# Optimization experiments

Hardware: AMD Instinct MI355X
Metric: run time of the kernel (lower is better)

Reference implementation:

```python
"""Hybrid bidirectional encoder block: one layer of a trunk that runs two token mixers side by side as parallel head groups (Hymba-style), wrapped in a Conformer-style macaron pair of half-step SwiGLU FFNs. Final RMSNorm at the end.

Per layer:
  x = x + 0.5 * SwiGLU_1(RMSNorm(x))
  h = RMSNorm(x); p = h @ W_in   (one combined projection, columns split between mixers)
  Hyena group (1024 ch, 8 channel groups): centred width-3 depthwise conv, gates x0,x1,v,
      y = x0 * (T(v * x1) + d * (v * x1)), where T is a two-sided implicit long convolution done with FFT.
  GLA group (4 heads, dk=128, dv=256): bidirectional chunked gated linear attention with
      low-rank data-dependent decay (separate forward / backward gates), head RMSNorm, swish output gate.
  x = x + concat(norm(hyena), norm(gla)) @ W_out
  x = x + 0.5 * SwiGLU_2(RMSNorm(x))
out = RMSNorm(x)

Input x: (BATCH, SEQ, D_MODEL) float32. Output: (BATCH, SEQ, D_MODEL).
"""
import math
import jax, jax.numpy as jnp
from jax import lax
import numpy as np

D_MODEL = 2048
BATCH = 1
SEQ = 8192
DEPTH = 1

EPS = 1e-6
D_FF = 5632
HY_WIDTH = 1024
HY_GROUPS = 8
SHORT_CONV = 3
FILTER_EMB = 33
FILTER_HIDDEN = 64
SHORT_DECAY_PCT = 0.3
LONG_DECAY_PCT = 1.5
DECAY_TARGET = 1e-2
GLA_HEADS = 4
GLA_DK = 128
GLA_DV = 256
GLA_KW = GLA_HEADS * GLA_DK
GLA_VW = GLA_HEADS * GLA_DV
GATE_RANK = 16
GATE_TEMP = 16.0
CHUNK = 64
MIX_WIDTH = HY_WIDTH + GLA_VW
IN_COLS = 3 * HY_WIDTH + 2 * GLA_KW + 2 * GLA_VW + 2 * GATE_RANK


F32 = jnp.float32


def rmsnorm(x, g):
    xf = x.astype(F32)
    y = xf * lax.rsqrt(jnp.mean(xf * xf, axis=-1, keepdims=True) + EPS)
    return (y * g.astype(F32)).astype(x.dtype)


def group_rmsnorm(y, g, groups):
    shp = y.shape
    yf = y.astype(F32).reshape(shp[:-1] + (groups, shp[-1] // groups))
    yf = yf * lax.rsqrt(jnp.mean(yf * yf, axis=-1, keepdims=True) + EPS)
    return yf.reshape(shp) * g.astype(F32)


def macaron_half_ffn(x, norm_g, w_gate, w_up, w_down):
    h = rmsnorm(x, norm_g)
    return x + 0.5 * ((jax.nn.silu(h @ w_gate) * (h @ w_up)) @ w_down)


def centred_short_conv(u, w, b):
    L = u.shape[1]
    half = SHORT_CONV // 2
    up = jnp.pad(u, ((0, 0), (half, half), (0, 0)))
    out = b
    for tap in range(SHORT_CONV):
        out = out + up[:, tap:tap + L] * w[tap]
    return out


def hyena_filter(L, w1, b1, f1, w2, b2, f2, w3, b3, f3, w4):
    c = lambda a: a.astype(F32)
    t = jnp.linspace(0.0, 1.0, L, dtype=F32)[:, None]
    bands = (FILTER_EMB - 1) // 2
    freqs = jnp.linspace(1e-4, bands - 1, bands, dtype=F32)[None, :]
    ang = (2.0 * math.pi / L) * jnp.arange(L, dtype=F32)[:, None] * freqs
    z = jnp.concatenate([t, jnp.cos(ang), -jnp.sin(ang)], axis=-1)
    hid = jnp.sin(c(f1) * (z @ c(w1) + c(b1)))
    hid = jnp.sin(c(f2) * (hid @ c(w2) + c(b2)))
    hid = jnp.sin(c(f3) * (hid @ c(w3) + c(b3)))
    h = hid @ c(w4)
    min_decay = math.log(DECAY_TARGET) / LONG_DECAY_PCT
    max_decay = math.log(DECAY_TARGET) / SHORT_DECAY_PCT
    deltas = jnp.abs(jnp.linspace(min_decay, max_decay, HY_WIDTH, dtype=F32))
    window = jnp.exp(-t * deltas[None, :])
    h_fwd = h[:, :HY_WIDTH] * window
    h_bwd = h[:, HY_WIDTH:] * window
    filt = jnp.concatenate([h_fwd, jnp.zeros((1, HY_WIDTH), F32), h_bwd[1:][::-1]], axis=0)
    return filt / jnp.sum(jnp.abs(filt), axis=0, keepdims=True)


def bidir_fft_conv(u, filt):
    L = u.shape[1]
    U = jnp.fft.rfft(u, n=2 * L, axis=1)
    K = jnp.fft.rfft(filt, n=2 * L, axis=0)
    return jnp.fft.irfft(U * K[None], n=2 * L, axis=1)[:, :L]


def hyena_mixer(u, conv_w, conv_b, w1, b1, f1, w2, b2, f2, w3, b3, f3, w4, skip, out_g):
    L = u.shape[1]
    u = centred_short_conv(u, conv_w, conv_b)
    x0, x1, v = jnp.split(u, 3, axis=-1)
    filt = hyena_filter(L, w1, b1, f1, w2, b2, f2, w3, b3, f3, w4)
    z = (v * x1).astype(F32)
    z = bidir_fft_conv(z, filt) + z * skip.astype(F32)
    y = z * x0.astype(F32)
    return group_rmsnorm(y, out_g, HY_GROUPS).astype(u.dtype)


def gla_chunked(q, k, v, g, include_diag):
    B, H, L, dk = q.shape
    dv = v.shape[-1]
    n = L // CHUNK
    rs = lambda a: a.reshape(B, H, n, CHUNK, a.shape[-1])
    q, k, v, g = rs(q), rs(k), rs(v), rs(g)
    b = jnp.cumsum(g, axis=3)
    b_last = b[:, :, :, -1:]
    q_in = q * jnp.exp(b)
    k_in = k * jnp.exp(-b)
    k_st = k * jnp.exp(b_last - b)
    att = jnp.einsum('bhncd,bhnsd->bhncs', q_in, k_in)
    mask = jnp.tril(jnp.ones((CHUNK, CHUNK), dtype=bool), 0 if include_diag else -1)
    att = jnp.where(mask, att, 0.0)
    o_intra = jnp.einsum('bhncs,bhnsv->bhncv', att, v)
    kv = jnp.einsum('bhncd,bhncv->bhndv', k_st, v)
    chunk_decay = jnp.exp(b_last[:, :, :, 0])

    def step(S, inp):
        q_c, dec_c, kv_c = inp
        o = jnp.einsum('bhcd,bhdv->bhcv', q_c, S)
        S = dec_c[..., None] * S + kv_c
        return S, o

    xs = (jnp.moveaxis(q_in, 2, 0), jnp.moveaxis(chunk_decay, 2, 0), jnp.moveaxis(kv, 2, 0))
    _, o_inter = lax.scan(step, jnp.zeros((B, H, dk, dv), F32), xs)
    o = o_intra + jnp.moveaxis(o_inter, 0, 2)
    return o.reshape(B, H, L, dv)


def gla_mixer(q, k, v, r, lr_f, lr_b, w_a2_f, b_a_f, w_a2_b, b_a_b, out_g):
    B, L, _ = q.shape
    heads = lambda a, d: a.astype(F32).reshape(B, L, GLA_HEADS, d).transpose(0, 2, 1, 3)
    g_f = jax.nn.log_sigmoid((lr_f @ w_a2_f + b_a_f).astype(F32)) / GATE_TEMP
    g_b = jax.nn.log_sigmoid((lr_b @ w_a2_b + b_a_b).astype(F32)) / GATE_TEMP
    qh = heads(q, GLA_DK) * (GLA_DK ** -0.5)
    kh = heads(k, GLA_DK)
    vh = heads(v, GLA_DV)
    gf = heads(g_f, GLA_DK)
    gb = heads(g_b, GLA_DK)
    flip = lambda a: a[:, :, ::-1]
    o_f = gla_chunked(qh, kh, vh, gf, True)
    o_b = flip(gla_chunked(flip(qh), flip(kh), flip(vh), flip(gb), False))
    o = (o_f + o_b).transpose(0, 2, 1, 3).reshape(B, L, GLA_VW)
    o = group_rmsnorm(o, out_g, GLA_HEADS)
    return (o * jax.nn.silu(r.astype(F32))).astype(q.dtype)


def setup_inputs(seed: int = 0) -> dict:
    key = jax.random.key(seed)
    ks = jax.random.split(key, 40)
    ctr = [0]

    def nxt():
        ctr[0] += 1
        return ks[ctr[0] - 1]

    def nrm(shape, scale):
        return scale * jax.random.normal(nxt(), shape, F32)

    def gain(shape):
        return 1.0 + 0.01 * jax.random.normal(nxt(), shape, F32)

    Dp = DEPTH
    return {
        'x': jax.random.normal(nxt(), (BATCH, SEQ, D_MODEL), F32),
        'ffn1_norm': gain((Dp, D_MODEL)),
        'ffn1_w_gate': nrm((Dp, D_MODEL, D_FF), D_MODEL ** -0.5),
        'ffn1_w_up': nrm((Dp, D_MODEL, D_FF), D_MODEL ** -0.5),
        'ffn1_w_down': nrm((Dp, D_FF, D_MODEL), D_FF ** -0.5),
        'mix_norm': gain((Dp, D_MODEL)),
        'w_in': nrm((Dp, D_MODEL, IN_COLS), D_MODEL ** -0.5),
        'hy_conv_w': nrm((Dp, SHORT_CONV, 3 * HY_WIDTH), SHORT_CONV ** -0.5),
        'hy_conv_b': nrm((Dp, 3 * HY_WIDTH), 0.02),
        'flt_w1': nrm((Dp, FILTER_EMB, FILTER_HIDDEN), FILTER_EMB ** -0.5),
        'flt_b1': nrm((Dp, FILTER_HIDDEN), 0.02),
        'flt_f1': gain((Dp, FILTER_HIDDEN)),
        'flt_w2': nrm((Dp, FILTER_HIDDEN, FILTER_HIDDEN), FILTER_HIDDEN ** -0.5),
        'flt_b2': nrm((Dp, FILTER_HIDDEN), 0.02),
        'flt_f2': gain((Dp, FILTER_HIDDEN)),
        'flt_w3': nrm((Dp, FILTER_HIDDEN, FILTER_HIDDEN), FILTER_HIDDEN ** -0.5),
        'flt_b3': nrm((Dp, FILTER_HIDDEN), 0.02),
        'flt_f3': gain((Dp, FILTER_HIDDEN)),
        'flt_w4': nrm((Dp, FILTER_HIDDEN, 2 * HY_WIDTH), FILTER_HIDDEN ** -0.5),
        'hy_skip': nrm((Dp, HY_WIDTH), 1.0),
        'hy_out_norm': gain((Dp, HY_WIDTH)),
        'gla_w_a2_f': nrm((Dp, GATE_RANK, GLA_KW), GATE_RANK ** -0.5),
        'gla_b_a_f': nrm((Dp, GLA_KW), 0.1),
        'gla_w_a2_b': nrm((Dp, GATE_RANK, GLA_KW), GATE_RANK ** -0.5),
        'gla_b_a_b': nrm((Dp, GLA_KW), 0.1),
        'gla_out_norm': gain((Dp, GLA_VW)),
        'w_out': nrm((Dp, MIX_WIDTH, D_MODEL), MIX_WIDTH ** -0.5),
        'ffn2_norm': gain((Dp, D_MODEL)),
        'ffn2_w_gate': nrm((Dp, D_MODEL, D_FF), D_MODEL ** -0.5),
        'ffn2_w_up': nrm((Dp, D_MODEL, D_FF), D_MODEL ** -0.5),
        'ffn2_w_down': nrm((Dp, D_FF, D_MODEL), D_FF ** -0.5),
        'final_norm': gain((D_MODEL,)),
    }


def reference(x, ffn1_norm, ffn1_w_gate, ffn1_w_up, ffn1_w_down, mix_norm, w_in,
              hy_conv_w, hy_conv_b, flt_w1, flt_b1, flt_f1, flt_w2, flt_b2, flt_f2,
              flt_w3, flt_b3, flt_f3, flt_w4, hy_skip, hy_out_norm,
              gla_w_a2_f, gla_b_a_f, gla_w_a2_b, gla_b_a_b, gla_out_norm, w_out,
              ffn2_norm, ffn2_w_gate, ffn2_w_up, ffn2_w_down, final_norm):
    split_sizes = [3 * HY_WIDTH, GLA_KW, GLA_KW, GLA_VW, GLA_VW, GATE_RANK, GATE_RANK]
    split_idx = [int(i) for i in np.cumsum(split_sizes)[:-1]]
    for l in range(DEPTH):
        x = macaron_half_ffn(x, ffn1_norm[l], ffn1_w_gate[l], ffn1_w_up[l], ffn1_w_down[l])
        h = rmsnorm(x, mix_norm[l])
        p = h @ w_in[l]
        p_hy, q, k, v, r, lr_f, lr_b = jnp.split(p, split_idx, axis=-1)
        y_hy = hyena_mixer(p_hy, hy_conv_w[l], hy_conv_b[l],
                           flt_w1[l], flt_b1[l], flt_f1[l], flt_w2[l], flt_b2[l], flt_f2[l],
                           flt_w3[l], flt_b3[l], flt_f3[l], flt_w4[l], hy_skip[l], hy_out_norm[l])
        y_gla = gla_mixer(q, k, v, r, lr_f, lr_b, gla_w_a2_f[l], gla_b_a_f[l],
                          gla_w_a2_b[l], gla_b_a_b[l], gla_out_norm[l])
        x = x + jnp.concatenate([y_hy, y_gla], axis=-1) @ w_out[l]
        x = macaron_half_ffn(x, ffn2_norm[l], ffn2_w_gate[l], ffn2_w_up[l], ffn2_w_down[l])
    return rmsnorm(x, final_norm)
```

## Files before the change

kernel.hip:

```cpp
#include <hip/hip_runtime.h>
#include <hip/hip_cooperative_groups.h>
#include <cstdio>
#include <cstdint>
namespace cg = cooperative_groups;

namespace pg8 {
#define PG8_LAS __attribute__((address_space(3)))
typedef unsigned short bf16_t;
typedef short bf16x8 __attribute__((ext_vector_type(8)));
typedef float f32x4 __attribute__((ext_vector_type(4)));
typedef unsigned u32x4 __attribute__((ext_vector_type(4)));
constexpr int BM = 256, BK = 64, HALF = 128, HTB = HALF * BK * 2  , STAGE_BYTES = 8 * HTB, NXCD = 8, WGM = 8;

__host__ __device__ __forceinline__ int lds_byte(int r, int c) { const int st = (r >> 4) * 2 + (c >> 5), rr = r & 15, cc = c & 31, ob = rr * 64 + cc * 2; return st * 1024 + (ob ^ (((ob >> 9) & 1) << 5)); }
__host__ __device__ __forceinline__ void stage_rc(int b, int& R, int& C) { const int st = b / 1024, sb = b % 1024, swz = sb ^ (((sb >> 9) & 1) << 5); R = (st >> 1) * 16 + swz / 64; C = (st & 1) * 32 + (swz % 64) / 2; }
__host__ __device__ __forceinline__ int perm32(int rho) { const int n = rho >> 4, i = rho & 15; return 8 * (i >> 2) + 4 * n + (i & 3); }

struct Unit { int pm, pn; };
struct Gemm { const bf16_t* A; const bf16_t* Bt; int M, N, K; };

struct StaticOrder {
    int nM, nN, nwg, G, c;
    __host__ __device__ void init(int M, int N, int G_, int c_) { nM = M / BM; nN = N / BM; nwg = nM * nN; G = G_; c = c_; }
    __host__ __device__ bool next(int i, Unit& u) const {
// ... 17 lines not shown
    __device__ __forceinline__ void operator()(const f32x4 (&acc)[2][2][4][2], const Unit& u, int wr, int wc, int fr, int fq) const {
        const int row0 = u.pm * BM + wr * 64 + fr, col0 = u.pn * 128 + wc * 32 + 8 * fq;
#pragma unroll
        for (int ai = 0; ai < 2; ++ai)
#pragma unroll
            for (int m = 0; m < 4; ++m) {
                const int row = row0 + ai * HALF + m * 16; const float rs = rstd_of(rowss[row]);
                float v[8];
#pragma unroll
                for (int n = 0; n < 2; ++n)
#pragma unroll
                    for (int j = 0; j < 4; ++j) v[n * 4 + j] = silu_f(acc[ai][0][m][n][j] * rs) * (acc[ai][1][m][n][j] * rs);
                u32x4 w; w.x = cvt_pk_bf16(v[0], v[1]); w.y = cvt_pk_bf16(v[2], v[3]); w.z = cvt_pk_bf16(v[4], v[5]); w.w = cvt_pk_bf16(v[6], v[7]);
                *(u32x4*)(O + (size_t)row * ldc + col0) = w;
            }
    }
};
struct EpiResid {
    static constexpr bool PERM = false, AFTER_DRAIN = false;
    const float* base; const bf16_t* base16; bf16_t* ob; float* rowss; float scale;
    __device__ __forceinline__ void operator()(const f32x4 (&acc)[2][2][4][2], const Unit& u, int wr, int wc, int fr, int fq) const {
        const int row0 = u.pm * BM + wr * 64 + fr, col0 = u.pn * BM + wc * 32 + 4 * fq;
#pragma unroll
        for (int ai = 0; ai < 2; ++ai)
#pragma unroll
            for (int m = 0; m < 4; ++m) {
                const int row = row0 + ai * HALF + m * 16; float ss = 0.f;
#pragma unroll
                for (int bj = 0; bj < 2; ++bj)
#pragma unroll
                    for (int n = 0; n < 2; ++n) {
                        const size_t off = (size_t)row * 2048 + col0 + bj * HALF + n * 16;
                        f32x4 b;
                        if (base) b = __builtin_nontemporal_load((const f32x4*)(base + off));
                        else { const u32x2 r = *(const u32x2*)(base16 + off); b = (f32x4){__builtin_bit_cast(float, r.x << 16), __builtin_bit_cast(float, r.x & 0xffff0000u), __builtin_bit_cast(float, r.y << 16), __builtin_bit_cast(float, r.y & 0xffff0000u)}; }
                        const f32x4 v = b + acc[ai][bj][m][n] * scale;
                        { u32x2 w; w.x = cvt_pk_bf16(v[0], v[1]); w.y = cvt_pk_bf16(v[2], v[3]); *(u32x2*)(ob + off) = w; }
                        ss += (v[0] * v[0] + v[1] * v[1]) + (v[2] * v[2] + v[3] * v[3]);
                    }
                ss += __shfl_xor(ss, 16); ss += __shfl_xor(ss, 32);
                if (rowss && fq == 0) atomicAdd(rowss + row, ss);
            }
    }
};
struct EpiP {
    static constexpr bool PERM = true, AFTER_DRAIN = false;
    bf16_t* phy; bf16_t* pr; const float* rowss;
    __device__ __forceinline__ void operator()(const f32x4 (&acc)[2][2][4][2], const Unit& u, int wr, int wc, int fr, int fq) const {
        const int row0 = u.pm * BM + wr * 64 + fr;
        bf16_t* O; int ldc, colt;
        if (u.pn < 12) { O = phy; ldc = 3072; colt = u.pn * BM; } else { O = pr; ldc = 3072; colt = (u.pn - 12) * BM; }
        const int col0 = colt + wc * 32 + 8 * fq;
#pragma unroll
        for (int ai = 0; ai < 2; ++ai)
#pragma unroll
            for (int m = 0; m < 4; ++m) {
                const int row = row0 + ai * HALF + m * 16; const float rs = rstd_of(rowss[row]);
#pragma unroll
                for (int bj = 0; bj < 2; ++bj) {
                    const f32x4 v0 = acc[ai][bj][m][0] * rs, v1 = acc[ai][bj][m][1] * rs;
                    u32x4 w; w.x = cvt_pk_bf16(v0[0], v0[1]); w.y = cvt_pk_bf16(v0[2], v0[3]); w.z = cvt_pk_bf16(v1[0], v1[1]); w.w = cvt_pk_bf16(v1[2], v1[3]);
                    *(u32x4*)(O + (size_t)row * ldc + col0 + bj * HALF) = w;
                }
            }
    }
};

// ... 36 lines not shown
#pragma unroll
                for (int bj = 0; bj < 2; ++bj)
#pragma unroll
                    for (int n = 0; n < 2; ++n) {
                        const size_t off = (size_t)row * 2048 + col0 + bj * HALF + n * 16;
                        const u32x2 r = *(const u32x2*)(base16 + off);
                        const f32x4 v = (f32x4){__builtin_bit_cast(float, r.x << 16), __builtin_bit_cast(float, r.x & 0xffff0000u), __builtin_bit_cast(float, r.y << 16), __builtin_bit_cast(float, r.y & 0xffff0000u)} + acc[ai][bj][m][n] * scale;
                        acc[ai][bj][m][n] = v; ss += (v[0] * v[0] + v[1] * v[1]) + (v[2] * v[2] + v[3] * v[3]);
                    }
                ss += __shfl_xor(ss, 16); ss += __shfl_xor(ss, 32);
                if (fq == 0) atomicAdd(rowss + row, ss);
            }
        asm volatile("s_waitcnt vmcnt(0)" ::: "memory");
        __syncthreads();
        if (threadIdx.x == 0) {
            unsigned* c = cnt + 64 * u.pm;
            __builtin_amdgcn_fence(__ATOMIC_RELEASE, "agent"); asm volatile("s_waitcnt vmcnt(0)" ::: "memory");
            __hip_atomic_fetch_add(c, 1u, __ATOMIC_RELAXED, __HIP_MEMORY_SCOPE_AGENT);
            unsigned spins = 0;
            while (__hip_atomic_load(c, __ATOMIC_RELAXED, __HIP_MEMORY_SCOPE_AGENT) < 8u) { __builtin_amdgcn_s_sleep(2); if (++spins > (1u << 22)) break; }
            __builtin_amdgcn_fence(__ATOMIC_ACQUIRE, "agent"); asm volatile("s_waitcnt vmcnt(0)" ::: "memory");
        }
        __syncthreads();
#pragma unroll
        for (int ai = 0; ai < 2; ++ai)
#pragma unroll
            for (int m = 0; m < 4; ++m) {
                const int row = row0 + ai * HALF + m * 16; const float rs = rstd_of(__hip_atomic_load(rowss + row, __ATOMIC_RELAXED, __HIP_MEMORY_SCOPE_AGENT));
#pragma unroll
                for (int bj = 0; bj < 2; ++bj)
#pragma unroll
                    for (int n = 0; n < 2; ++n) {
                        const int col = col0 + bj * HALF + n * 16; const f32x4 gg = *(const f32x4*)(g + col);
                        __builtin_nontemporal_store(acc[ai][bj][m][n] * rs * gg, (f32x4*)(out + (size_t)row * 2048 + col));
                    }
            }
    }
};
template <class Epi, class Sched, bool ALIGN_EPI = false, bool SP2 = false>
__device__ __forceinline__ void gemm_phase(PG8_LAS unsigned char* lds, const Gemm g, const Sched& S, const Epi& E) {
    int tid_ = threadIdx.x; asm volatile("" : "+v"(tid_));
    const int tid = tid_, wid = __builtin_amdgcn_readfirstlane(tid >> 6), lane = tid & 63, wr = wid >> 2, wc = wid & 3, fr = lane & 15, fq = lane >> 4;
    const int K = g.K, nt = K / BK;
    unsigned voffA[2], voffB[2];
#pragma unroll
    for (int i = 0; i < 2; ++i) { int R, C; stage_rc(tid * 16 + i * 8192, R, C); const int Rb = Epi::PERM ? ((R & ~31) + perm32(R & 31)) : R;
        voffA[i] = (unsigned)(R * K + C) * 2u; voffB[i] = (unsigned)(Rb * K + C) * 2u; }
    const size_t kstep = (size_t)(BK * 2);
    const size_t hstep = (size_t)HALF * K * 2;
    const size_t tstep = 2 * hstep;
    const unsigned ldsw = (unsigned)wid * 1024u;
    const int aoff = lds_byte(wr * 64 + fr, fq * 8), boff = lds_byte(wc * 32 + fr, fq * 8);
#define PG8_SA(b, h) (((b) * 2 + (h)) * HTB)
#define PG8_SB(b, h) ((4 + (b) * 2 + (h)) * HTB)
#define PG8_STAGE(bufoff, gbase, voff) do { _Pragma("unroll") for (int _i = 0; _i < 2; ++_i) \
        __builtin_amdgcn_global_load_lds((const unsigned*)((const char*)(gbase) + (voff)[_i]), (PG8_LAS unsigned*)(lds + (bufoff) + ldsw + _i * 8192), 16, 0, 0); } while (0)
#define PG8_LDA(dst, b, h) do { _Pragma("unroll") for (int m = 0; m < 4; ++m) _Pragma("unroll") for (int k = 0; k < 2; ++k) dst[m][k] = *(const PG8_LAS bf16x8*)(lds + PG8_SA(b, h) + aoff + m * 2048 + k * 1024); } while (0)
#define PG8_LDB(dst, b, h) do { _Pragma("unroll") for (int n = 0; n < 2; ++n) _Pragma("unroll") for (int k = 0; k < 2; ++k) dst[n][k] = *(const PG8_LAS bf16x8*)(lds + PG8_SB(b, h) + boff + n * 2048 + k * 1024); } while (0)
#define PG8_MMA(ai, bj, At, Bt) do { __builtin_amdgcn_s_setprio(1); _Pragma("unroll") for (int m = 0; m < 4; ++m) _Pragma("unroll") for (int n = 0; n < 2; ++n) _Pragma("unroll") for (int k = 0; k < 2; ++k) \
        acc[ai][bj][m][n] = __builtin_amdgcn_mfma_f32_16x16x32_bf16(Bt[n][k], At[m][k], acc[ai][bj][m][n], 0, 0, 0); __builtin_amdgcn_s_setprio(0); } while (0)
#define PG8_WAIT_V(n) asm volatile("s_waitcnt vmcnt(" #n ")" ::: "memory")
#define PG8_WAIT_L(n) asm volatile("s_waitcnt lgkmcnt(" #n ")" ::: "memory")
#define PG8_BAR __builtin_amdgcn_s_barrier()
#define PG8_SCHED __builtin_amdgcn_sched_barrier(0)
    Unit cur, nxt; int ui = 0;
    if (!S.next(0, cur)) return;
    f32x4 acc[2][2][4][2];
// ... 174 lines not shown
__device__ __forceinline__ void convert_dn(const float* wd, unsigned char* ws, LAS unsigned char* lds, int gw, int ngw, int lane, int wave) {
    LAS float* scr = (LAS float*)(lds + wave * 8448); bf16_t* WDN = (bf16_t*)(ws + WS_WDN);
#pragma unroll 1
    for (int it = gw; it < IT_FF; it += ngw) transpose_item(wd, FF, DM, WDN, 0, nullptr, scr, it, lane);
}
__device__ __forceinline__ void convert_tail1(const Params& p, LAS unsigned char* lds, int gw, int ngw, int lane, int wave) {
    LAS float* scr = (LAS float*)(lds + wave * 8448); unsigned char* ws = p.ws;
    constexpr int IT_IN = (DM / 64) * (NIN / 32), IT_OUT = (DM / 64) * (DM / 32);
#pragma unroll 1
    for (int it = gw; it < IT_FF + IT_IN + IT_OUT; it += ngw) {
        if (it < IT_FF) transpose_item(p.in[4], FF, DM, (bf16_t*)(ws + WS_WDN), 0, nullptr, scr, it, lane);
        else if (it < IT_FF + IT_IN) transpose_item(p.in[6], DM, NIN, (bf16_t*)(ws + WS_WIN), 0, p.in[5], scr, it - IT_FF, lane);
        else transpose_item(p.in[26], DM, DM, (bf16_t*)(ws + WS_WOUT), 0, nullptr, scr, it - IT_FF - IT_IN, lane);
    }
}
__device__ __forceinline__ void hid_pass(const Params& p, LAS float* sm, const LAS float* WL, int pos0, int tid) {
    const float* b1 = p.in[10]; const float* f1 = p.in[11]; const float* b2 = p.in[13]; const float* f2 = p.in[14]; const float* b3 = p.in[16]; const float* f3 = p.in[17];
    bf16_t* hidx = (bf16_t*)(p.ws + WS_HID);
    const int pp = tid >> 6, j = tid & 63, pos = pos0 + pp;
    LAS float* Z = sm; LAS float* H1 = sm + 512; LAS float* H2 = sm + 1024;
    const LAS float* w1 = WL; const LAS float* w2 = WL + 33 * 64; const LAS float* w3 = w2 + 64 * 64;
    if (j < 33) {
        float z;
        if (j == 0) z = (float)pos / 8191.0f;
        else {
            const int b = (j - 1) & 15; const float fj = 1e-4f + (float)b * ((15.0f - 1e-4f) / 15.0f);
            const double r = (double)pos * (double)fj * (1.0 / 8192.0); const float fr = (float)(r - floor(r));
            float s, c; sincospif(2.0f * fr, &s, &c);
            z = (j <= 16) ? c : -s;
        }
        Z[pp * 40 + j] = z;
    }
    __syncthreads();
    float a = b1[j];
#pragma unroll 11
    for (int f = 0; f < 33; ++f) a += Z[pp * 40 + f] * w1[f * 64 + j];
    H1[pp * 64 + j] = sinf(f1[j] * a);
    __syncthreads();
    a = b2[j];
#pragma unroll 16
    for (int k = 0; k < 64; ++k) a += H1[pp * 64 + k] * w2[k * 64 + j];
    H2[pp * 64 + j] = sinf(f2[j] * a);
    __syncthreads();
    a = b3[j];
#pragma unroll 16
    for (int k = 0; k < 64; ++k) a += H2[pp * 64 + k] * w3[k * 64 + j];
    { const float h3 = sinf(f3[j] * a); const unsigned hi = f2bf(h3); bf16_t* hr = hidx + (size_t)pos * 256 + j; hr[0] = (bf16_t)hi; hr[64] = (bf16_t)f2bf(h3 - bf2f(hi)); hr[128] = (bf16_t)hi; hr[192] = 0; }
}
__device__ __forceinline__ void phase0(const Params& p, LAS unsigned char* lds, int tid, int lane, int wave, int mask) {
    const int G = gridDim.x, gw = blockIdx.x * 8 + wave, ngw = G * 8;
    unsigned char* ws = p.ws;
    if (mask & 1) convert_gu(p.in[2], p.in[3], p.in[1], ws, lds, gw, ngw, lane, wave);
    const int gt = blockIdx.x * NT + tid, ngt = G * NT;
    {
      float* rs = (float*)(ws + WS_ROWSS) + L; for (int i = gt; i < 3 * L; i += ngt) rs[i] = 0.f; }
    { const float* w4 = p.in[18]; bf16_t* tx = (bf16_t*)(ws + WS_W4T);
      for (int i = gt; i < 2048 * 64; i += ngt) { const int c = i >> 6, k = i & 63; const float v = w4[k * 2048 + c]; const unsigned hi = f2bf(v); bf16_t* tr = tx + (size_t)c * 256 + k; tr[0] = (bf16_t)hi; tr[64] = (bf16_t)hi; tr[128] = (bf16_t)f2bf(v - bf2f(hi)); tr[192] = 0; } }
    if (mask & 4) {
        const float* x = p.in[0]; bf16_t* xb = (bf16_t*)(ws + WS_XB); float* rs = (float*)(ws + WS_ROWSS);
#pragma unroll 1
        for (int m = gw; m < L; m += ngw) {
            const f32x4* xr = (const f32x4*)(x + (size_t)m * DM) + lane; u32x2* o = (u32x2*)(xb + (size_t)m * DM) + lane; float s = 0.f;
#pragma unroll
            for (int j = 0; j < 8; ++j) { const f32x4 v = __builtin_nontemporal_load(xr + 64 * j); s += (v[0] * v[0] + v[1] * v[1]) + (v[2] * v[2] + v[3] * v[3]);
                u32x2 w; w.x = pk2(v[0], v[1]); w.y = pk2(v[2], v[3]); o[64 * j] = w; }
            s = wave_sum(s); if (lane == 0) rs[m] = s;
        }
    }
    __syncthreads();
    if (mask & 8) { LAS float* WL = (LAS float*)lds + 2048;
      for (int i = tid; i < 33 * 64; i += NT) WL[i] = p.in[9][i];
      for (int i = tid; i < 64 * 64; i += NT) { WL[33 * 64 + i] = p.in[12][i]; WL[33 * 64 + 64 * 64 + i] = p.in[15][i]; }
      __syncthreads();
#pragma unroll 1
      for (int ps = blockIdx.x; ps < L / 8; ps += G) { hid_pass(p, (LAS float*)lds, WL, ps * 8, tid); __syncthreads(); } }
}

__device__ __forceinline__ void convT_fetch(const bf16_t* phy, int tile, int tid, u32x4 (&rw)[4]) {
    const int t0 = (tile >> 4) * 64, c0 = (tile & 15) * 64;
#pragma unroll
    for (int k = 0; k < 4; ++k) { const int idx = tid + NT * k; rw[k] = (u32x4){0u, 0u, 0u, 0u};
        if (idx < 3 * 66 * 8) { const int s = idx / 528, r = (idx % 528) >> 3, c8 = (idx & 7) * 8, tt = t0 - 1 + r;
            if (tt >= 0 && tt < L) rw[k] = __builtin_nontemporal_load((const u32x4*)(phy + (size_t)tt * PHY_LD + s * HYW + c0 + c8)); } }
}
__device__ __forceinline__ void convT_tile(const Params& p, LAS unsigned char* lds, int tile, int tid, const u32x4 (&rw)[4]) {
    bf16_t* zT = (bf16_t*)(p.ws + WS_ZT); bf16_t* x0T = (bf16_t*)(p.ws + WS_X0T);
    const float* cw = p.in[7]; const float* cb = p.in[8];
    LAS float* zt = (LAS float*)lds; LAS float* xt = zt + 64 * 65;
    LAS bf16_t* raw = (LAS bf16_t*)(lds + 33280);
    const int t0 = (tile >> 4) * 64, c0 = (tile & 15) * 64;
#pragma unroll
    for (int k = 0; k < 4; ++k) { const int idx = tid + NT * k; if (idx < 3 * 66 * 8) { const int s = idx / 528, r = (idx % 528) >> 3, c8 = (idx & 7) * 8; *(LAS u32x4*)(raw + (s * 66 + r) * 64 + c8) = rw[k]; } }
    const int c = tid & 63, tg = tid >> 6;
    float w[3][3], b[3];
#pragma unroll
    for (int s = 0; s < 3; ++s) { const int col = s * HYW + c0 + c; b[s] = cb[col];
#pragma unroll
        for (int tap = 0; tap < 3; ++tap) w[s][tap] = cw[tap * 3 * HYW + col]; }
    __syncthreads();
#pragma unroll
    for (int i = 0; i < 8; ++i) {
        const int tl = tg * 8 + i; float u[3];
#pragma unroll
        for (int s = 0; s < 3; ++s) { float a = b[s];
#pragma unroll
            for (int tap = 0; tap < 3; ++tap) a += w[s][tap] * bf2f(raw[(s * 66 + tl + tap) * 64 + c]);
            u[s] = a; }
        zt[c * 65 + tl] = u[2] * u[1]; xt[c * 65 + tl] = u[0];
    }
    __syncthreads();
    { const int t = tid & 63, cg8 = tid >> 6;
#pragma unroll
      for (int i = 0; i < 8; ++i) { const int cc = cg8 * 8 + i; zT[(size_t)(c0 + cc) * L + t0 + t] = (bf16_t)f2bf(zt[cc * 65 + t]); x0T[(size_t)(c0 + cc) * L + t0 + t] = (bf16_t)f2bf(xt[cc * 65 + t]); } }
    __syncthreads();
}

// ... 70 lines not shown
#pragma unroll
        for (int mt = 0; mt < 8; ++mt) { acc[mt][0] = (f32x4){0.f, 0.f, 0.f, 0.f}; acc[mt][1] = (f32x4){0.f, 0.f, 0.f, 0.f}; }
#pragma unroll
        for (int ks = 0; ks < 2; ++ks) {
            const bf16x8 b0 = ldfrag(vT, 72, v0, 32 * ks, lane), b1 = ldfrag(vT, 72, v0 + 16, 32 * ks, lane);
#pragma unroll
            for (int mt = 0; mt < 8; ++mt) { const bf16x8 a = ldfrag(kstT + dr * 128 * 72, 72, 16 * mt, 32 * ks, lane);
                acc[mt][0] = __builtin_amdgcn_mfma_f32_16x16x32_bf16(a, b0, acc[mt][0], 0, 0, 0);
                acc[mt][1] = __builtin_amdgcn_mfma_f32_16x16x32_bf16(a, b1, acc[mt][1], 0, 0, 0); }
        }
        bf16_t* S = ST + ((size_t)(dr * 4 + h) * 128 + n) * 32768;
#pragma unroll
        for (int mt = 0; mt < 8; ++mt)
#pragma unroll
            for (int nt = 0; nt < 2; ++nt) { u32x2 w; w.x = pk2(acc[mt][nt][0], acc[mt][nt][1]); w.y = pk2(acc[mt][nt][2], acc[mt][nt][3]);
                *(u32x2*)(S + (size_t)(v0 + 16 * nt + (lane & 15)) * 128 + 16 * mt + 4 * q4) = w; }
    }
    __syncthreads();
}

#ifndef REP_FA
#define REP_FA 0
#endif
#ifndef REP_FB
#define REP_FB 0
#endif
__device__ __forceinline__ void lr_task(const Params& p, LAS unsigned char* lds, int task, int tid, int lane, int wave) {
    const bf16_t* xb = (const bf16_t*)(p.ws + WS_XB); const bf16_t* wt = (const bf16_t*)(p.ws + WS_WIN) + (size_t)NING * DM;
    const float* rowss1 = (const float*)(p.ws + WS_ROWSS) + L; float* lr = (float*)(p.ws + WS_LR);
    const int mt = wave >> 2, nt = (wave >> 1) & 1, kh = wave & 1, fr = lane & 15, q4 = lane >> 4, t0 = task * 32;
    const bf16_t* ap = xb + (size_t)(t0 + 16 * mt + fr) * DM + kh * 1024 + 8 * q4; const bf16_t* bp = wt + (size_t)(16 * nt + fr) * DM + kh * 1024 + 8 * q4;
    f32x4 acc = (f32x4){0.f, 0.f, 0.f, 0.f};
#pragma unroll 1
    for (int kb = 0; kb < 4; ++kb) { bf16x8 a[8], b[8];
#pragma unroll
        for (int u = 0; u < 8; ++u) { a[u] = *(const bf16x8*)(ap + (kb * 8 + u) * 32); b[u] = *(const bf16x8*)(bp + (kb * 8 + u) * 32); }
#pragma unroll
        for (int u = 0; u < 8; ++u) acc = __builtin_amdgcn_mfma_f32_16x16x32_bf16(a[u], b[u], acc, 0, 0, 0); }
    LAS f32x4* ex = (LAS f32x4*)lds;
    if (kh) ex[(wave >> 1) * 64 + lane] = acc;
    __syncthreads();
    if (!kh) { const f32x4 o = ex[(wave >> 1) * 64 + lane];
#pragma unroll
        for (int r = 0; r < 4; ++r) { const int t = t0 + 16 * mt + 4 * q4 + r; lr[(size_t)t * 32 + 16 * nt + fr] = (acc[r] + o[r]) * pg8::rstd_of(rowss1[t]); } }
    __syncthreads();
}
__device__ __forceinline__ c2 cmul(c2 a, c2 b) { return mk2(a.x * b.x - a.y * b.y, a.x * b.y + a.y * b.x); }
__device__ __forceinline__ c2 twid(int m) { const float r = (float)m * (1.0f / 16384.0f); return mk2(__builtin_amdgcn_cosf(r), -__builtin_amdgcn_sinf(r)); }
__device__ __forceinline__ c2 cmulc(c2 a, c2 b) { return mk2(a.x * b.x + a.y * b.y, a.y * b.x - a.x * b.y); }
#define XI(i) ((i) + ((i) >> 5))
constexpr int XPAD_BYTES = (FN + FN / 32) * 8;
__constant__ const float C16c[8] = {1.f, 0.9238795325112867f, 0.7071067811865476f, 0.3826834323650898f, 0.f, -0.3826834323650898f, -0.7071067811865476f, -0.9238795325112867f};
__constant__ const float C16s[8] = {0.f, 0.3826834323650898f, 0.7071067811865476f, 0.9238795325112867f, 1.f, 0.9238795325112867f, 0.7071067811865476f, 0.3826834323650898f};
template <int R, bool INV, int UNR> __device__ __forceinline__ void fft_pass(LAS c2* X, int lo, int tid) {
    constexpr int RAD = 1 << R;
    const int stride = 1 << lo, ls = lo + R - 1;
    int tt = tid; asm volatile("" : "+v"(tt));
#pragma unroll 1
    for (int g = tt; g < FN / RAD; g += NT) {
        const int j0 = g & (stride - 1), i = ((g - j0) << R) + j0;
        c2 e[RAD];
#pragma unroll
        for (int q = 0; q < RAD; ++q) e[q] = X[XI(i + q * stride)];
#pragma unroll
        for (int t = 0; t < R; ++t) {
            const int Hq = INV ? (1 << t) : (RAD >> (t + 1));
            const c2 base = twid(j0 << (INV ? (13 - lo - t) : (13 - ls + t)));
#pragma unroll
            for (int bf = 0; bf < RAD / 2; ++bf) {
                const int qm = bf & (Hq - 1), q = ((bf - qm) << 1) + qm, k16 = qm * (8 / Hq);
                const c2 w = (k16 == 0) ? base : cmul(base, mk2(C16c[k16], -C16s[k16]));
// ... 3 lines not shown
        }
#pragma unroll
        for (int q = 0; q < RAD; ++q) X[XI(i + q * stride)] = e[q];
    }
    __syncthreads();
}
__device__ __forceinline__ void fft_dif(LAS c2* X, int tid) { fft_pass<4, false, 2>(X, 10, tid); fft_pass<4, false, 2>(X, 6, tid); fft_pass<4, false, 2>(X, 2, tid); fft_pass<2, false, 4>(X, 0, tid); }
__device__ __forceinline__ void fft_dit_inv(LAS c2* X, int tid) { fft_pass<2, true, 4>(X, 0, tid); fft_pass<4, true, 2>(X, 2, tid); fft_pass<4, true, 2>(X, 6, tid); fft_pass<4, true, 2>(X, 10, tid); }
__device__ __forceinline__ int br14(int x) { return (int)(__brev((unsigned)x) >> 18); }
__device__ __forceinline__ float block_sum(float v, LAS float* red, int tid, int lane, int wave) {
    v = wave_sum(v); __syncthreads(); if (lane == 0) red[wave] = v; __syncthreads();
    float s = 0.f;
#pragma unroll
    for (int i = 0; i < 8; ++i) s += red[i];
    return s;
}
__device__ __forceinline__ void hyena_fft_pair(const Params& p, LAS unsigned char* lds, int pair, int tid, int lane, int wave) {
    const int c = pair * 2;
    const float* skip = p.in[19];
    bf16_t* zT = (bf16_t*)(p.ws + WS_ZT); const bf16_t* x0T = (const bf16_t*)(p.ws + WS_X0T);
    f32x4* SK = (f32x4*)(p.ws + WS_SK) + (size_t)blockIdx.x * SK_STRIDE;
    LAS c2* X = (LAS c2*)lds; LAS float* red = (LAS float*)(lds + XPAD_BYTES);
    const float dmin = -3.0701134573253945f, dmax = -15.350567286626973f;
    const float del0 = fabsf(dmin + (float)c * ((dmax - dmin) / 1023.0f)), del1 = fabsf(dmin + (float)(c + 1) * ((dmax - dmin) / 1023.0f));
    float n0 = 0.f, n1 = 0.f, inv0 = 0.f, inv1 = 0.f;
#pragma unroll 1
    for (int rb = 0; rb <= REP_FB; ++rb) {
    n0 = 0.f; n1 = 0.f;
    {
        const bf16_t* ff = (const bf16_t*)p.out + (size_t)c * L; const bf16_t* fb = (const bf16_t*)p.out + (size_t)(HYW + c) * L;
#pragma unroll 1
        for (int ub = 0; ub < 2; ++ub) { float f0[8], f1[8], g0[8], g1[8];
#pragma unroll
            for (int u = 0; u < 8; ++u) { const int i = tid + NT * (ub * 8 + u); f0[u] = bf2f(__builtin_nontemporal_load(ff + i)); f1[u] = bf2f(__builtin_nontemporal_load(ff + L + i)); g0[u] = bf2f(__builtin_nontemporal_load(fb + i)); g1[u] = bf2f(__builtin_nontemporal_load(fb + L + i)); }
#pragma unroll
            for (int u = 0; u < 8; ++u) { const int i = tid + NT * (ub * 8 + u);
                X[XI(i)] = mk2(f0[u], f1[u]); n0 += fabsf(f0[u]); n1 += fabsf(f1[u]);
                if (i >= 1) { X[XI(FN - i)] = mk2(g0[u], g1[u]); n0 += fabsf(g0[u]); n1 += fabsf(g1[u]); } } }
    }
    if (tid == 0) X[XI(L)] = mk2(0.f, 0.f);
    inv0 = 1.0f / block_sum(n0, red, tid, lane, wave); inv1 = 1.0f / block_sum(n1, red, tid, lane, wave);
    __syncthreads();
    fft_dif(X, tid);
#pragma unroll 2
    for (int m = tid; m < FN / 2; m += NT) { const int pp = 2 * m, k = br14(pp), pm = br14((FN - k) & (FN - 1)); const c2 F = X[XI(pp)], Fm = X[XI(pm)];
        SK[m] = (f32x4){0.5f * (F.x + Fm.x), 0.5f * (F.y - Fm.y), 0.5f * (F.y + Fm.y), -0.5f * (F.x - Fm.x)}; }
    if (tid == 0) { const c2 F = X[XI(1)]; SK[FN / 2] = (f32x4){F.x, 0.f, F.y, 0.f}; }
    __syncthreads();
    }
    { float za[16], zb[16];
#pragma unroll
      for (int u = 0; u < 16; ++u) { za[u] = bf2f(zT[(size_t)c * L + tid + NT * u]); zb[u] = bf2f(zT[(size_t)(c + 1) * L + tid + NT * u]); }
#pragma unroll
      for (int u = 0; u < 16; ++u) { X[XI(tid + NT * u)] = mk2(za[u], zb[u]); X[XI(L + tid + NT * u)] = mk2(0.f, 0.f); } }
    __syncthreads();
    fft_dif(X, tid);
#pragma unroll 2
    for (int m = tid; m < FN / 2; m += NT) {
        const int pp = 2 * m, k = br14(pp); const f32x4 kk = SK[m]; const c2 K1 = mk2(kk[0], kk[1]), K2 = mk2(kk[2], kk[3]);
        if (k == 0) { const c2 F = X[XI(0)]; X[XI(0)] = mk2(F.x * K1.x, F.y * K2.x);
            const f32x4 kh = SK[FN / 2]; const c2 F1 = X[XI(1)]; X[XI(1)] = mk2(F1.x * kh[0], F1.y * kh[2]); }
        else { const int pm = br14(FN - k); const c2 F = X[XI(pp)], Fm = X[XI(pm)];
            const c2 Z1 = mk2(0.5f * (F.x + Fm.x), 0.5f * (F.y - Fm.y)), Z2 = mk2(0.5f * (F.y + Fm.y), -0.5f * (F.x - Fm.x));
            const c2 A = cmul(Z1, K1), B = cmul(Z2, K2);
            X[XI(pp)] = mk2(A.x - B.y, A.y + B.x); X[XI(pm)] = mk2(A.x + B.y, -A.y + B.x); }
    }
    __syncthreads();
    fft_dit_inv(X, tid);
    const float sk0 = skip[c], sk1 = skip[c + 1], sc = 1.0f / (float)FN;
#pragma unroll 1
    for (int ub = 0; ub < 2; ++ub) { float z0[8], z1[8], x0[8], x1[8];
#pragma unroll
        for (int u = 0; u < 8; ++u) { const int i = tid + NT * (ub * 8 + u); const size_t o0 = (size_t)c * L + i, o1 = (size_t)(c + 1) * L + i; z0[u] = bf2f(zT[o0]); z1[u] = bf2f(zT[o1]); x0[u] = bf2f(__builtin_nontemporal_load(x0T + o0)); x1[u] = bf2f(__builtin_nontemporal_load(x0T + o1)); }
#pragma unroll
        for (int u = 0; u < 8; ++u) { const int i = tid + NT * (ub * 8 + u); const size_t o0 = (size_t)c * L + i, o1 = (size_t)(c + 1) * L + i; const c2 y = X[XI(i)];
            zT[o0] = (bf16_t)f2bf((y.x * sc * inv0 + sk0 * z0[u]) * x0[u]); zT[o1] = (bf16_t)f2bf((y.y * sc * inv1 + sk1 * z1[u]) * x1[u]); } }
    __syncthreads();
}
__device__ __forceinline__ void gla_scan(const Params& p, int tid) {
    unsigned* ST = (unsigned*)(p.ws + WS_ST); const float* dec = (const float*)(p.ws + WS_DEC);
    const int gt = blockIdx.x * NT + tid, ngt = gridDim.x * NT;
#pragma unroll 1
    for (int e = gt; e < 8 * 16384; e += ngt) {
        const int dh = e >> 14, idx = e & 16383, dir = dh >> 2, h = dh & 3, d = (2 * idx) & 127;
        unsigned* base = ST + (size_t)dh * 128 * 16384 + idx;
        const float* db = dec + ((size_t)dir * 128 * 4 + h) * 128 + d;
        float s0 = 0.f, s1 = 0.f;
#pragma unroll 1
        for (int nb = 0; nb < 128; nb += 16) {
            unsigned kv[16]; c2 dc[16];
#pragma unroll
            for (int u = 0; u < 16; ++u) { const int n = dir ? 127 - (nb + u) : nb + u; kv[u] = __builtin_nontemporal_load(base + (size_t)n * 16384); dc[u] = *(const c2*)(db + (size_t)n * 512); }
#pragma unroll
            for (int u = 0; u < 16; ++u) { const int n = dir ? 127 - (nb + u) : nb + u; base[(size_t)n * 16384] = pk2(s0, s1);
                s0 = dc[u].x * s0 + bf2f(kv[u] & 0xffffu); s1 = dc[u].y * s1 + bf2f(kv[u] >> 16); }
        }
    }
}

__device__ __forceinline__ void gla_out_item(const Params& p, LAS unsigned char* lds, int item, int tid, int lane, int wave) {
    const int h = item & 3, n = item >> 2, t0 = n * 64;
    const bf16_t* pr = (const bf16_t*)(p.ws + WS_PR); const bf16_t* ST = (const bf16_t*)(p.ws + WS_ST); bf16_t* mix = (bf16_t*)(p.ws + WS_MIX);
    const float* og = p.in[25];
    LAS bf16_t* qin = (LAS bf16_t*)lds;
    LAS bf16_t* kin = (LAS bf16_t*)(lds + 34816);
    LAS bf16_t* vT = (LAS bf16_t*)(lds + 69632);
    LAS bf16_t* P = (LAS bf16_t*)(lds + 106496);
    LAS float* lrs = (LAS float*)(lds + 115712); LAS float* tot = (LAS float*)(lds + 123904); LAS float* red = (LAS float*)(lds + 125952);
    gla_stage(pr, (const float*)(p.ws + WS_LR), t0, h, lrs, vT, tid);
    const int d = tid & 127, dir = (tid >> 7) & 1, half = tid >> 8;
    GateW gw; gate_load(p, dir, h, d, gw);
    const bf16_t* qp = pr + (size_t)t0 * PR_LD + PR_Q + h * 128 + d;
    unsigned short kr[8], qr[8];
#pragma unroll
    for (int u = 0; u < 8; ++u) { const int q = half * 32 + u, t = dir ? 63 - q : q; qr[u] = qp[(size_t)t * PR_LD]; kr[u] = qp[(size_t)t * PR_LD + (PR_K - PR_Q)]; }
    __syncthreads();
    float sum = 0.f;
#pragma unroll 4
    for (int s = 0; s < 32; ++s) { const int q = half * 32 + s, t = dir ? 63 - q : q; sum += gate_eval(gw, lrs + t * 32 + dir * 16); }
    tot[(dir * 2 + half) * 128 + d] = sum;
    __syncthreads();
    {
        float b = half ? tot[(dir * 2 + 0) * 128 + d] : 0.f;
#pragma unroll 1
        for (int sg = 0; sg < 4; ++sg) {
// ... 12 lines not shown
    const int q4 = lane >> 4, fr = lane & 15;
#pragma unroll 1
    for (int ti = 0; ti < 2; ++ti) {
        const int id = wave * 2 + ti, tt = id >> 2, st = id & 3;
        f32x4 af = (f32x4){0.f, 0.f, 0.f, 0.f}, ab = (f32x4){0.f, 0.f, 0.f, 0.f};
        if (tt >= st) {
#pragma unroll
            for (int ks = 0; ks < 4; ++ks) af = __builtin_amdgcn_mfma_f32_16x16x32_bf16(ldfrag(qin, 136, 16 * tt, 32 * ks, lane), ldfrag(kin, 136, 16 * st, 32 * ks, lane), af, 0, 0, 0); }
        if (tt <= st) {
#pragma unroll
            for (int ks = 0; ks < 4; ++ks) ab = __builtin_amdgcn_mfma_f32_16x16x32_bf16(ldfrag(qin + 64 * 136, 136, 16 * tt, 32 * ks, lane), ldfrag(kin + 64 * 136, 136, 16 * st, 32 * ks, lane), ab, 0, 0, 0); }
#pragma unroll
        for (int r = 0; r < 4; ++r) { const int t = 16 * tt + 4 * q4 + r, s = 16 * st + fr; P[t * 72 + s] = (bf16_t)f2bf(t >= s ? af[r] : ab[r]); }
    }
    __syncthreads();
    f32x4 acc[2][4];
#pragma unroll
    for (int mt = 0; mt < 2; ++mt)
#pragma unroll
        for (int nt = 0; nt < 4; ++nt) acc[mt][nt] = (f32x4){0.f, 0.f, 0.f, 0.f};
    const int v0 = wave * 32;
#pragma unroll
    for (int ks = 0; ks < 2; ++ks) {
        const bf16x8 a0 = ldfrag(vT, 72, v0, 32 * ks, lane), a1 = ldfrag(vT, 72, v0 + 16, 32 * ks, lane);
#pragma unroll
        for (int nt = 0; nt < 4; ++nt) { const bf16x8 b = ldfrag(P, 72, 16 * nt, 32 * ks, lane);
            acc[0][nt] = __builtin_amdgcn_mfma_f32_16x16x32_bf16(a0, b, acc[0][nt], 0, 0, 0); acc[1][nt] = __builtin_amdgcn_mfma_f32_16x16x32_bf16(a1, b, acc[1][nt], 0, 0, 0); }
    }
#pragma unroll 1
    for (int dr = 0; dr < 2; ++dr) {
        const bf16_t* S = ST + ((size_t)(dr * 4 + h) * 128 + n) * 32768;
        bf16x8 sa[4][2];
#pragma unroll
        for (int ks = 0; ks < 4; ++ks) { sa[ks][0] = __builtin_nontemporal_load((const bf16x8*)(S + (size_t)(v0 + fr) * 128 + 32 * ks + 8 * q4)); sa[ks][1] = __builtin_nontemporal_load((const bf16x8*)(S + (size_t)(v0 + 16 + fr) * 128 + 32 * ks + 8 * q4)); }
#pragma unroll
        for (int ks = 0; ks < 4; ++ks)
#pragma unroll
            for (int nt = 0; nt < 4; ++nt) { const bf16x8 b = ldfrag(qin + dr * 64 * 136, 136, 16 * nt, 32 * ks, lane);
                acc[0][nt] = __builtin_amdgcn_mfma_f32_16x16x32_bf16(sa[ks][0], b, acc[0][nt], 0, 0, 0); acc[1][nt] = __builtin_amdgcn_mfma_f32_16x16x32_bf16(sa[ks][1], b, acc[1][nt], 0, 0, 0); }
    }
#pragma unroll
    for (int nt = 0; nt < 4; ++nt) { float ss = 0.f;
#pragma unroll
        for (int mt = 0; mt < 2; ++mt) ss += (acc[mt][nt][0] * acc[mt][nt][0] + acc[mt][nt][1] * acc[mt][nt][1]) + (acc[mt][nt][2] * acc[mt][nt][2] + acc[mt][nt][3] * acc[mt][nt][3]);
        ss += __shfl_xor(ss, 16); ss += __shfl_xor(ss, 32);
        if (q4 == 0) red[wave * 64 + 16 * nt + fr] = ss; }
    __syncthreads();
#pragma unroll
    for (int nt = 0; nt < 4; ++nt) { const int t = 16 * nt + fr; float ss = 0.f;
#pragma unroll
        for (int w = 0; w < 8; ++w) ss += red[w * 64 + t];
        const float rs = rsqrtf(ss * (1.0f / 256.0f) + 1e-6f);
#pragma unroll
        for (int mt = 0; mt < 2; ++mt) { const int v = v0 + 16 * mt + 4 * q4; const f32x4 g = *(const f32x4*)(og + h * 256 + v);
            const u32x2 rw = *(const u32x2*)(pr + (size_t)(t0 + t) * PR_LD + PR_R + h * 256 + v);
            const float r0 = bf2f(rw.x & 0xffffu), r1 = bf2f(rw.x >> 16), r2 = bf2f(rw.y & 0xffffu), r3 = bf2f(rw.y >> 16);
            u32x2 w; w.x = pk2(acc[mt][nt][0] * rs * g[0] * silu_f(r0), acc[mt][nt][1] * rs * g[1] * silu_f(r1));
            w.y = pk2(acc[mt][nt][2] * rs * g[2] * silu_f(r2), acc[mt][nt][3] * rs * g[3] * silu_f(r3));
            *(u32x2*)(mix + (size_t)(t0 + t) * DM + HYW + h * 256 + v) = w; }
    }
    __syncthreads();
}
__device__ __forceinline__ void hynorm_tile(const Params& p, LAS unsigned char* lds, int tile, int tid) {
    const bf16_t* yT = (const bf16_t*)(p.ws + WS_ZT); bf16_t* mix = (bf16_t*)(p.ws + WS_MIX); const float* og = p.in[20];
    LAS float* yt = (LAS float*)lds; LAS float* red = yt + 128 * 65;
    const int g = tile & 7, t0 = (tile >> 3) * 64, c0 = g * 128;
    { const int t = tid & 63, cg8 = tid >> 6; float ss = 0.f;
#pragma unroll
      for (int i = 0; i < 16; ++i) { const int cc = cg8 * 16 + i; const float v = bf2f(__builtin_nontemporal_load(yT + (size_t)(c0 + cc) * L + t0 + t)); yt[cc * 65 + t] = v; ss += v * v; }
      red[cg8 * 64 + t] = ss; }
    __syncthreads();
    { const int c2 = (tid & 63) * 2, tg = tid >> 6; const float g0 = og[c0 + c2], g1 = og[c0 + c2 + 1];
#pragma unroll
      for (int i = 0; i < 8; ++i) { const int t = tg * 8 + i; float ss = 0.f;
#pragma unroll
          for (int w = 0; w < 8; ++w) ss += red[w * 64 + t];
          const float rs = rsqrtf(ss * (1.0f / 128.0f) + 1e-6f);
          *(unsigned*)(mix + (size_t)(t0 + t) * DM + c0 + c2) = pk2(yt[c2 * 65 + t] * rs * g0, yt[(c2 + 1) * 65 + t] * rs * g1); } }
    __syncthreads();
}

#define XB_TMO      128
#define XB_XCNT(j)  (256  + 64 * (j))
#define XB_XSUB(j)  (1280 + 64 * (j))
#define XB_XGEN(j)  (2304 + 64 * (j))
#define XB_TOP      3328
#define XB_TOPGEN   3392
#define XCD_BAR_WORDS 3456
#define XB_SPIN_CAP (1u << 18)

__device__ __forceinline__ unsigned xb_ld(unsigned* p)              { return __hip_atomic_load(p, __ATOMIC_RELAXED, __HIP_MEMORY_SCOPE_AGENT); }
__device__ __forceinline__ unsigned xb_add(unsigned* p, unsigned v) { return __hip_atomic_fetch_add(p, v, __ATOMIC_RELAXED, __HIP_MEMORY_SCOPE_AGENT); }
__device__ __forceinline__ unsigned xb_xcc_id() { return (unsigned)__builtin_amdgcn_s_getreg((3 << 11) | 20) & 0xFu; }
#define XB_SPIN(cond, bar) do { unsigned _sp = 0; while (cond) { __builtin_amdgcn_s_sleep(1); \
    if ((++_sp & 255u) == 0u) { if (xb_ld(&(bar)[XB_TMO])) break; if (_sp > XB_SPIN_CAP) { atomicAdd(&(bar)[XB_TMO], 1u); break; } } } } while (0)

struct XcdBarrier {
    unsigned* bar; unsigned x;
    volatile LAS unsigned* st;
};

__device__ __forceinline__ XcdBarrier xcd_barrier_post(unsigned* bar, volatile LAS unsigned* st) {
// ... 188 lines not shown
```

Baseline: 1.564 ms.

## Drop nontemporal hints, vectorize filter MLP dot products, deepen MFMA load batch

Replaces nontemporal loads and stores with ordinary cached accesses in several phases: the residual epilogue, final output, conv input, FFT filter loads, scan state and GLA state reads. The hidden-filter MLP now reads LDS with float4 loads into four independent accumulators, which shortens the serial dependency chain. A small MFMA loop batches 16 fragment loads per iteration instead of 8. These are separate micro-tweaks that trade cache pollution and register pressure for better reuse and more instruction-level parallelism.

```diff
diff --git a/kernel.hip b/kernel.hip
--- a/kernel.hip
+++ b/kernel.hip
@@ -73,7 +73,7 @@
                     for (int n = 0; n < 2; ++n) {
                         const size_t off = (size_t)row * 2048 + col0 + bj * HALF + n * 16;
                         f32x4 b;
-                        if (base) b = __builtin_nontemporal_load((const f32x4*)(base + off));
+                        if (base) b = *(const f32x4*)(base + off);
                         else { const u32x2 r = *(const u32x2*)(base16 + off); b = (f32x4){__builtin_bit_cast(float, r.x << 16), __builtin_bit_cast(float, r.x & 0xffff0000u), __builtin_bit_cast(float, r.y << 16), __builtin_bit_cast(float, r.y & 0xffff0000u)}; }
                         const f32x4 v = b + acc[ai][bj][m][n] * scale;
                         { u32x2 w; w.x = cvt_pk_bf16(v[0], v[1]); w.y = cvt_pk_bf16(v[2], v[3]); *(u32x2*)(ob + off) = w; }
@@ -176,7 +176,7 @@
 #pragma unroll
                     for (int n = 0; n < 2; ++n) {
                         const int col = col0 + bj * HALF + n * 16; const f32x4 gg = *(const f32x4*)(g + col);
-                        __builtin_nontemporal_store(acc[ai][bj][m][n] * rs * gg, (f32x4*)(out + (size_t)row * 2048 + col));
+                        *(f32x4*)(out + (size_t)row * 2048 + col) = acc[ai][bj][m][n] * rs * gg;
                     }
             }
     }
@@ -417,19 +417,25 @@
         Z[pp * 40 + j] = z;
     }
     __syncthreads();
-    float a = b1[j];
-#pragma unroll 11
-    for (int f = 0; f < 33; ++f) a += Z[pp * 40 + f] * w1[f * 64 + j];
+    float a, a0 = b1[j] + Z[pp * 40 + 32] * w1[32 * 64 + j], a1 = 0.f, a2 = 0.f, a3 = 0.f;
+#pragma unroll
+    for (int k4 = 0; k4 < 8; ++k4) { const f32x4 h = *(const LAS f32x4*)(Z + pp * 40 + 4 * k4);
+        a0 += h[0] * w1[(4 * k4 + 0) * 64 + j]; a1 += h[1] * w1[(4 * k4 + 1) * 64 + j]; a2 += h[2] * w1[(4 * k4 + 2) * 64 + j]; a3 += h[3] * w1[(4 * k4 + 3) * 64 + j]; }
+    a = (a0 + a1) + (a2 + a3);
     H1[pp * 64 + j] = sinf(f1[j] * a);
     __syncthreads();
-    a = b2[j];
-#pragma unroll 16
-    for (int k = 0; k < 64; ++k) a += H1[pp * 64 + k] * w2[k * 64 + j];
+    a0 = b2[j]; a1 = 0.f; a2 = 0.f; a3 = 0.f;
+#pragma unroll
+    for (int k4 = 0; k4 < 16; ++k4) { const f32x4 h = *(const LAS f32x4*)(H1 + pp * 64 + 4 * k4);
+        a0 += h[0] * w2[(4 * k4 + 0) * 64 + j]; a1 += h[1] * w2[(4 * k4 + 1) * 64 + j]; a2 += h[2] * w2[(4 * k4 + 2) * 64 + j]; a3 += h[3] * w2[(4 * k4 + 3) * 64 + j]; }
+    a = (a0 + a1) + (a2 + a3);
     H2[pp * 64 + j] = sinf(f2[j] * a);
     __syncthreads();
-    a = b3[j];
-#pragma unroll 16
-    for (int k = 0; k < 64; ++k) a += H2[pp * 64 + k] * w3[k * 64 + j];
+    a0 = b3[j]; a1 = 0.f; a2 = 0.f; a3 = 0.f;
+#pragma unroll
+    for (int k4 = 0; k4 < 16; ++k4) { const f32x4 h = *(const LAS f32x4*)(H2 + pp * 64 + 4 * k4);
+        a0 += h[0] * w3[(4 * k4 + 0) * 64 + j]; a1 += h[1] * w3[(4 * k4 + 1) * 64 + j]; a2 += h[2] * w3[(4 * k4 + 2) * 64 + j]; a3 += h[3] * w3[(4 * k4 + 3) * 64 + j]; }
+    a = (a0 + a1) + (a2 + a3);
     { const float h3 = sinf(f3[j] * a); const unsigned hi = f2bf(h3); bf16_t* hr = hidx + (size_t)pos * 256 + j; hr[0] = (bf16_t)hi; hr[64] = (bf16_t)f2bf(h3 - bf2f(hi)); hr[128] = (bf16_t)hi; hr[192] = 0; }
 }
 __device__ __forceinline__ void phase0(const Params& p, LAS unsigned char* lds, int tid, int lane, int wave, int mask) {
@@ -466,7 +472,7 @@
 #pragma unroll
     for (int k = 0; k < 4; ++k) { const int idx = tid + NT * k; rw[k] = (u32x4){0u, 0u, 0u, 0u};
         if (idx < 3 * 66 * 8) { const int s = idx / 528, r = (idx % 528) >> 3, c8 = (idx & 7) * 8, tt = t0 - 1 + r;
-            if (tt >= 0 && tt < L) rw[k] = __builtin_nontemporal_load((const u32x4*)(phy + (size_t)tt * PHY_LD + s * HYW + c0 + c8)); } }
+            if (tt >= 0 && tt < L) rw[k] = *(const u32x4*)(phy + (size_t)tt * PHY_LD + s * HYW + c0 + c8); } }
 }
 __device__ __forceinline__ void convT_tile(const Params& p, LAS unsigned char* lds, int tile, int tid, const u32x4 (&rw)[4]) {
     bf16_t* zT = (bf16_t*)(p.ws + WS_ZT); bf16_t* x0T = (bf16_t*)(p.ws + WS_X0T);
@@ -603,11 +609,11 @@
     const bf16_t* ap = xb + (size_t)(t0 + 16 * mt + fr) * DM + kh * 1024 + 8 * q4; const bf16_t* bp = wt + (size_t)(16 * nt + fr) * DM + kh * 1024 + 8 * q4;
     f32x4 acc = (f32x4){0.f, 0.f, 0.f, 0.f};
 #pragma unroll 1
-    for (int kb = 0; kb < 4; ++kb) { bf16x8 a[8], b[8];
-#pragma unroll
-        for (int u = 0; u < 8; ++u) { a[u] = *(const bf16x8*)(ap + (kb * 8 + u) * 32); b[u] = *(const bf16x8*)(bp + (kb * 8 + u) * 32); }
-#pragma unroll
-        for (int u = 0; u < 8; ++u) acc = __builtin_amdgcn_mfma_f32_16x16x32_bf16(a[u], b[u], acc, 0, 0, 0); }
+    for (int kb = 0; kb < 2; ++kb) { bf16x8 a[16], b[16];
+#pragma unroll
+        for (int u = 0; u < 16; ++u) { a[u] = *(const bf16x8*)(ap + (kb * 16 + u) * 32); b[u] = *(const bf16x8*)(bp + (kb * 16 + u) * 32); }
+#pragma unroll
+        for (int u = 0; u < 16; ++u) acc = __builtin_amdgcn_mfma_f32_16x16x32_bf16(a[u], b[u], acc, 0, 0, 0); }
     LAS f32x4* ex = (LAS f32x4*)lds;
     if (kh) ex[(wave >> 1) * 64 + lane] = acc;
     __syncthreads();
@@ -677,7 +683,7 @@
 #pragma unroll 1
         for (int ub = 0; ub < 2; ++ub) { float f0[8], f1[8], g0[8], g1[8];
 #pragma unroll
-            for (int u = 0; u < 8; ++u) { const int i = tid + NT * (ub * 8 + u); f0[u] = bf2f(__builtin_nontemporal_load(ff + i)); f1[u] = bf2f(__builtin_nontemporal_load(ff + L + i)); g0[u] = bf2f(__builtin_nontemporal_load(fb + i)); g1[u] = bf2f(__builtin_nontemporal_load(fb + L + i)); }
+            for (int u = 0; u < 8; ++u) { const int i = tid + NT * (ub * 8 + u); f0[u] = bf2f(ff[i]); f1[u] = bf2f(ff[L + i]); g0[u] = bf2f(fb[i]); g1[u] = bf2f(fb[L + i]); }
 #pragma unroll
             for (int u = 0; u < 8; ++u) { const int i = tid + NT * (ub * 8 + u);
                 X[XI(i)] = mk2(f0[u], f1[u]); n0 += fabsf(f0[u]); n1 += fabsf(f1[u]);
@@ -716,7 +722,7 @@
 #pragma unroll 1
     for (int ub = 0; ub < 2; ++ub) { float z0[8], z1[8], x0[8], x1[8];
 #pragma unroll
-        for (int u = 0; u < 8; ++u) { const int i = tid + NT * (ub * 8 + u); const size_t o0 = (size_t)c * L + i, o1 = (size_t)(c + 1) * L + i; z0[u] = bf2f(zT[o0]); z1[u] = bf2f(zT[o1]); x0[u] = bf2f(__builtin_nontemporal_load(x0T + o0)); x1[u] = bf2f(__builtin_nontemporal_load(x0T + o1)); }
+        for (int u = 0; u < 8; ++u) { const int i = tid + NT * (ub * 8 + u); const size_t o0 = (size_t)c * L + i, o1 = (size_t)(c + 1) * L + i; z0[u] = bf2f(zT[o0]); z1[u] = bf2f(zT[o1]); x0[u] = bf2f(x0T[o0]); x1[u] = bf2f(x0T[o1]); }
 #pragma unroll
         for (int u = 0; u < 8; ++u) { const int i = tid + NT * (ub * 8 + u); const size_t o0 = (size_t)c * L + i, o1 = (size_t)(c + 1) * L + i; const c2 y = X[XI(i)];
             zT[o0] = (bf16_t)f2bf((y.x * sc * inv0 + sk0 * z0[u]) * x0[u]); zT[o1] = (bf16_t)f2bf((y.y * sc * inv1 + sk1 * z1[u]) * x1[u]); } }
@@ -735,7 +741,7 @@
         for (int nb = 0; nb < 128; nb += 16) {
             unsigned kv[16]; c2 dc[16];
 #pragma unroll
-            for (int u = 0; u < 16; ++u) { const int n = dir ? 127 - (nb + u) : nb + u; kv[u] = __builtin_nontemporal_load(base + (size_t)n * 16384); dc[u] = *(const c2*)(db + (size_t)n * 512); }
+            for (int u = 0; u < 16; ++u) { const int n = dir ? 127 - (nb + u) : nb + u; kv[u] = base[(size_t)n * 16384]; dc[u] = *(const c2*)(db + (size_t)n * 512); }
 #pragma unroll
             for (int u = 0; u < 16; ++u) { const int n = dir ? 127 - (nb + u) : nb + u; base[(size_t)n * 16384] = pk2(s0, s1);
                 s0 = dc[u].x * s0 + bf2f(kv[u] & 0xffffu); s1 = dc[u].y * s1 + bf2f(kv[u] >> 16); }
@@ -814,7 +820,7 @@
         const bf16_t* S = ST + ((size_t)(dr * 4 + h) * 128 + n) * 32768;
         bf16x8 sa[4][2];
 #pragma unroll
-        for (int ks = 0; ks < 4; ++ks) { sa[ks][0] = __builtin_nontemporal_load((const bf16x8*)(S + (size_t)(v0 + fr) * 128 + 32 * ks + 8 * q4)); sa[ks][1] = __builtin_nontemporal_load((const bf16x8*)(S + (size_t)(v0 + 16 + fr) * 128 + 32 * ks + 8 * q4)); }
+        for (int ks = 0; ks < 4; ++ks) { sa[ks][0] = *(const bf16x8*)(S + (size_t)(v0 + fr) * 128 + 32 * ks + 8 * q4); sa[ks][1] = *(const bf16x8*)(S + (size_t)(v0 + 16 + fr) * 128 + 32 * ks + 8 * q4); }
 #pragma unroll
         for (int ks = 0; ks < 4; ++ks)
 #pragma unroll
@@ -849,7 +855,7 @@
     const int g = tile & 7, t0 = (tile >> 3) * 64, c0 = g * 128;
     { const int t = tid & 63, cg8 = tid >> 6; float ss = 0.f;
 #pragma unroll
-      for (int i = 0; i < 16; ++i) { const int cc = cg8 * 16 + i; const float v = bf2f(__builtin_nontemporal_load(yT + (size_t)(c0 + cc) * L + t0 + t)); yt[cc * 65 + t] = v; ss += v * v; }
+      for (int i = 0; i < 16; ++i) { const int cc = cg8 * 16 + i; const float v = bf2f(yT[(size_t)(c0 + cc) * L + t0 + t]); yt[cc * 65 + t] = v; ss += v * v; }
       red[cg8 * 64 + t] = ss; }
     __syncthreads();
     { const int c2 = (tid & 63) * 2, tg = tid >> 6; const float g0 = og[c0 + c2], g1 = og[c0 + c2 + 1];
```

After: 1.554 ms. No clear change (-0.6%).
